# Kernel optimization log

Hardware: AMD Instinct MI355X
Metric: run time of the kernel (lower is better)

The kernel has to match this reference:

```python
"""Hybrid post-norm (DeepNorm) decoder layer with adaLN conditioning.

Sub-layer 1 (token mixing): differential attention (NoPE, causal) and a chunkwise mLSTM
matrix memory run in parallel on the same adaLN-modulated input. Each branch is projected
to D_MODEL, the branches are merged by per-channel sigmoid gates, and a single output
projection follows.
Sub-layer 2 (channel mixing): PEER product-key retrieval over N_KEYS^2 single-neuron experts.
Each sub-layer: h = LN(x)*(1+scale)+shift ; x <- LN_affine(ALPHA*x + gate*sublayer(h)).

Inputs:  x (BATCH, SEQ, D_MODEL), c (BATCH, D_MODEL), plus the parameters in setup_inputs().
Output:  (BATCH, SEQ, D_MODEL)
"""
import math
import jax, jax.numpy as jnp
from jax import lax
import numpy as np

D_MODEL = 1024
BATCH = 32
SEQ = 2048
DEPTH = 1

DA_HEADS = 8
DA_DK = 64
DA_DV = 2 * DA_DK
Q_BLOCK = 128
ML_HEADS = 4
ML_DK = 128
ML_DV = 256
ML_CHUNK = 128
CONV_K = 4
PEER_HEADS = 8
PEER_TOPK = 16
N_KEYS = 128
N_EXPERTS = N_KEYS * N_KEYS
PEER_DKEY = 128
PEER_CHUNK = 128

DA_QK_W = DA_HEADS * 2 * DA_DK
DA_V_W = DA_HEADS * DA_DV
ML_QK_W = ML_HEADS * ML_DK
ML_V_W = ML_HEADS * ML_DV
IN_SIZES = (DA_QK_W, DA_QK_W, DA_V_W, ML_QK_W, ML_QK_W, ML_V_W, ML_V_W,
            ML_HEADS, ML_HEADS, D_MODEL, D_MODEL)
IN_W = sum(IN_SIZES)

ALPHA = (2 * DEPTH) ** 0.25
BETA = (8 * DEPTH) ** -0.25
LN_EPS = 1e-5


def _split_cols(z, sizes):
    idx = np.cumsum(np.array(sizes))[:-1].tolist()
    return jnp.split(z, idx, axis=-1)


def _layer_norm(x):
    xf = x.astype(jnp.float32)
    mu = jnp.mean(xf, axis=-1, keepdims=True)
    var = jnp.mean(jnp.square(xf - mu), axis=-1, keepdims=True)
    return ((xf - mu) * lax.rsqrt(var + LN_EPS)).astype(x.dtype)


def _rms_norm(x, g):
    xf = x.astype(jnp.float32)
    y = xf * lax.rsqrt(jnp.mean(jnp.square(xf), axis=-1, keepdims=True) + LN_EPS)
    return y * g.astype(jnp.float32)


def _causal_depthwise_conv(x, w, b):
    C = x.shape[-1]
    y = lax.conv_general_dilated(x, w[:, None, :].astype(x.dtype), window_strides=(1,),
                                 padding=[(CONV_K - 1, 0)],
                                 dimension_numbers=('NWC', 'WIO', 'NWC'),
                                 feature_group_count=C)
    return y + b


def _diff_attention(q, k, v, lam, subln_g, lambda_init):
    dtype = v.dtype
    q = jnp.transpose(q, (0, 2, 3, 1, 4))
    k = jnp.transpose(k, (0, 2, 3, 1, 4))
    v = jnp.transpose(v, (0, 2, 1, 3)).astype(jnp.float32)
    S = q.shape[3]
    lamf = lam.astype(jnp.float32)
    lam_val = (jnp.exp(jnp.sum(lamf[0] * lamf[1])) - jnp.exp(jnp.sum(lamf[2] * lamf[3]))
               + lambda_init)
    scale = DA_DK ** -0.5
    outs = []
    for blk in range(S // Q_BLOCK):
        q0 = blk * Q_BLOCK
        kend = q0 + Q_BLOCK
        qb = q[:, :, :, q0:kend]
        kb = k[:, :, :, :kend]
        s = jnp.einsum('bhmqd,bhmkd->bhmqk', qb, kb).astype(jnp.float32) * scale
        mask = jnp.arange(kend)[None, :] <= (q0 + jnp.arange(Q_BLOCK))[:, None]
        p = jax.nn.softmax(jnp.where(mask, s, -jnp.inf), axis=-1)
        a = p[:, :, 0] - lam_val * p[:, :, 1]
        outs.append(jnp.einsum('bhqk,bhkd->bhqd', a, v[:, :, :kend]))
    o = jnp.concatenate(outs, axis=2)
    o = _rms_norm(o, subln_g) * (1.0 - lambda_init)
    B = o.shape[0]
    return jnp.transpose(o, (0, 2, 1, 3)).reshape(B, S, DA_HEADS * DA_DV).astype(dtype)


def _mlstm(q, k, v, i_pre, f_pre, norm_g):
    dtype = v.dtype
    B, S, H, _ = q.shape
    L = ML_CHUNK
    NC = S // L
    q = q.astype(jnp.float32)
    k = k.astype(jnp.float32) * (ML_DK ** -0.5)
    v = v.astype(jnp.float32)
    ig = i_pre.astype(jnp.float32)
    lf = jax.nn.log_sigmoid(f_pre.astype(jnp.float32))

    def to_chunks(t):
        return jnp.transpose(t.reshape(B, NC, L, H, t.shape[-1]), (1, 0, 3, 2, 4))

    def g_chunks(t):
        return jnp.transpose(t.reshape(B, NC, L, H), (1, 0, 3, 2))

    causal = jnp.tril(jnp.ones((L, L), dtype=bool))

    def step(carry, inp):
        C, n, m = carry
        qc, kc, vc, ic, fc = inp
        b = jnp.cumsum(fc, axis=-1)
        Dm = b[..., :, None] - b[..., None, :] + ic[..., None, :]
        Dm = jnp.where(causal, Dm, -jnp.inf)
        m_inter = b + m[..., None]
        m_t = jnp.maximum(m_inter, jnp.max(Dm, axis=-1))
        W = jnp.exp(Dm - m_t[..., None])
        P = W * jnp.einsum('bhtd,bhsd->bhts', qc, kc)
        inter = jnp.exp(m_inter - m_t)
        num = (jnp.einsum('bhts,bhsv->bhtv', P, vc)
               + inter[..., None] * jnp.einsum('bhvd,bhtd->bhtv', C, qc))
        nq = jnp.sum(P, axis=-1) + inter * jnp.einsum('bhd,bhtd->bht', n, qc)
        h = num / jnp.maximum(jnp.abs(nq), jnp.exp(-m_t))[..., None]
        m_new = m_t[..., -1]
        decay = jnp.exp(b[..., -1] + m - m_new)
        w_s = jnp.exp(b[..., -1:] - b + ic - m_new[..., None])
        C_new = decay[..., None, None] * C + jnp.einsum('bhsv,bhsd->bhvd', vc * w_s[..., None], kc)
        n_new = decay[..., None] * n + jnp.einsum('bhs,bhsd->bhd', w_s, kc)
        return (C_new, n_new, m_new), h

    init = (jnp.zeros((B, H, ML_DV, ML_DK), jnp.float32),
            jnp.zeros((B, H, ML_DK), jnp.float32),
            jnp.zeros((B, H), jnp.float32))
    _, hs = lax.scan(step, init, (to_chunks(q), to_chunks(k), to_chunks(v), g_chunks(ig), g_chunks(lf)))
    h = jnp.transpose(hs, (1, 0, 3, 2, 4)).reshape(B, S, H, ML_DV)
    h = _rms_norm(h, norm_g.reshape(H, ML_DV))
    return h.reshape(B, S, H * ML_DV).astype(dtype)


def _peer(h, w_q, sub_keys, u_tab, v_tab):
    B, S, D = h.shape
    T = B * S
    ht = h.reshape(T, D)
    q = (ht @ w_q).reshape(T, PEER_HEADS, 2, PEER_DKEY // 2)
    s = jnp.einsum('thpd,pnd->thpn', q, sub_keys).astype(jnp.float32)
    sv, si = lax.top_k(s, PEER_TOPK)
    cand = (sv[:, :, 0, :, None] + sv[:, :, 1, None, :]).reshape(T, PEER_HEADS, PEER_TOPK * PEER_TOPK)
    cv, ci = lax.top_k(cand, PEER_TOPK)
    i1 = jnp.take_along_axis(si[:, :, 0], ci // PEER_TOPK, axis=-1)
    i2 = jnp.take_along_axis(si[:, :, 1], ci % PEER_TOPK, axis=-1)
    eidx = i1 * N_KEYS + i2
    g = jax.nn.softmax(cv, axis=-1)
    nch = T // PEER_CHUNK

    def expert_block(args):
        hc, ec, gc = args
        uc = u_tab[ec]
        act = jax.nn.gelu(jnp.einsum('cd,chkd->chk', hc, uc), approximate=False)
        vc = v_tab[ec]
        return jnp.einsum('chk,chkd->cd', (gc * act).astype(hc.dtype), vc)

    out = lax.map(expert_block, (ht.reshape(nch, PEER_CHUNK, D),
                                 eidx.reshape(nch, PEER_CHUNK, PEER_HEADS, PEER_TOPK),
                                 g.reshape(nch, PEER_CHUNK, PEER_HEADS, PEER_TOPK)))
    return out.reshape(B, S, D)


def setup_inputs(seed: int = 0) -> dict:
    key = jax.random.key(seed)
    ks = jax.random.split(key, 26)
    f32 = jnp.float32
    nrm = lambda k, shape, s: jax.random.normal(k, shape, f32) * s
    gain = lambda k, shape: 1.0 + 0.02 * jax.random.normal(k, shape, f32)
    b_if = jnp.stack([0.1 * jax.random.normal(ks[4], (DEPTH, ML_HEADS), f32),
                      jnp.linspace(3.0, 6.0, ML_HEADS, dtype=f32)[None, :]
                      + 0.1 * jax.random.normal(ks[5], (DEPTH, ML_HEADS), f32)], axis=1)
    return {
        "x": nrm(ks[0], (BATCH, SEQ, D_MODEL), 1.0),
        "c": nrm(ks[1], (BATCH, D_MODEL), 1.0),
        "w_ada": nrm(ks[2], (DEPTH, D_MODEL, 6 * D_MODEL), 0.5 * D_MODEL ** -0.5),
        "b_ada": nrm(ks[3], (DEPTH, 6 * D_MODEL), 0.02),
        "w_in": nrm(ks[6], (DEPTH, D_MODEL, IN_W), D_MODEL ** -0.5),
        "b_if": b_if,
        "conv_w": nrm(ks[7], (DEPTH, CONV_K, 2 * ML_QK_W), CONV_K ** -0.5),
        "conv_b": nrm(ks[8], (DEPTH, 2 * ML_QK_W), 0.02),
        "da_lambda": nrm(ks[9], (DEPTH, 4, DA_DK), 0.1),
        "da_subln_g": gain(ks[10], (DEPTH, DA_DV)),
        "ml_norm_g": gain(ks[11], (DEPTH, ML_V_W)),
        "w_br_attn": nrm(ks[12], (DEPTH, DA_V_W, D_MODEL), BETA * DA_V_W ** -0.5),
        "w_br_mlstm": nrm(ks[13], (DEPTH, ML_V_W, D_MODEL), BETA * ML_V_W ** -0.5),
        "w_out": nrm(ks[14], (DEPTH, D_MODEL, D_MODEL), BETA * D_MODEL ** -0.5),
        "ln1_g": gain(ks[15], (DEPTH, D_MODEL)),
        "ln1_b": nrm(ks[16], (DEPTH, D_MODEL), 0.02),
        "peer_wq": nrm(ks[17], (DEPTH, D_MODEL, PEER_HEADS * PEER_DKEY), D_MODEL ** -0.5),
        "peer_keys": nrm(ks[18], (DEPTH, 2, N_KEYS, PEER_DKEY // 2), (PEER_DKEY // 2) ** -0.5),
        "peer_u": nrm(ks[19], (DEPTH, N_EXPERTS, D_MODEL), D_MODEL ** -0.5),
        "peer_v": nrm(ks[20], (DEPTH, N_EXPERTS, D_MODEL), BETA * PEER_HEADS ** -0.5),
        "ln2_g": gain(ks[21], (DEPTH, D_MODEL)),
        "ln2_b": nrm(ks[22], (DEPTH, D_MODEL), 0.02),
    }


def reference(x, c, w_ada, b_ada, w_in, b_if, conv_w, conv_b, da_lambda, da_subln_g,
              ml_norm_g, w_br_attn, w_br_mlstm, w_out, ln1_g, ln1_b, peer_wq, peer_keys,
              peer_u, peer_v, ln2_g, ln2_b):
    B, S, D = x.shape
    for l in range(DEPTH):
        mod = jax.nn.silu(c) @ w_ada[l] + b_ada[l]
        sh1, sc1, gt1, sh2, sc2, gt2 = jnp.split(mod[:, None, :], 6, axis=-1)

        h = _layer_norm(x) * (1.0 + sc1) + sh1
        z = h @ w_in[l]
        (da_q, da_k, da_v, ml_q, ml_k, ml_v, ml_o, ml_i, ml_f,
         g_attn, g_ml) = _split_cols(z, IN_SIZES)
        qk = jax.nn.silu(_causal_depthwise_conv(jnp.concatenate([ml_q, ml_k], axis=-1),
                                                conv_w[l], conv_b[l]))
        ml_q, ml_k = jnp.split(qk, 2, axis=-1)
        lambda_init = 0.8 - 0.6 * math.exp(-0.3 * l)
        ya = _diff_attention(da_q.reshape(B, S, DA_HEADS, 2, DA_DK),
                             da_k.reshape(B, S, DA_HEADS, 2, DA_DK),
                             da_v.reshape(B, S, DA_HEADS, DA_DV),
                             da_lambda[l], da_subln_g[l], lambda_init)
        ym = _mlstm(ml_q.reshape(B, S, ML_HEADS, ML_DK),
                    ml_k.reshape(B, S, ML_HEADS, ML_DK),
                    ml_v.reshape(B, S, ML_HEADS, ML_DV),
                    ml_i + b_if[l, 0], ml_f + b_if[l, 1], ml_norm_g[l])
        ym = ym * jax.nn.sigmoid(ml_o)
        y = (jax.nn.sigmoid(g_attn) * (ya @ w_br_attn[l])
             + jax.nn.sigmoid(g_ml) * (ym @ w_br_mlstm[l]))
        x = _layer_norm(ALPHA * x + gt1 * (y @ w_out[l])) * ln1_g[l] + ln1_b[l]

        h = _layer_norm(x) * (1.0 + sc2) + sh2
        yf = _peer(h, peer_wq[l], peer_keys[l], peer_u[l], peer_v[l])
        x = _layer_norm(ALPHA * x + gt2 * yf) * ln2_g[l] + ln2_b[l]
    return x
```

## Files before the change

kernel.hip:

```cpp
#include <hip/hip_runtime.h>
#include <hip/hip_bf16.h>
#include <cstdio>
#include <cstdint>
#include <cmath>

#define LAS __attribute__((address_space(3)))
#define GAS __attribute__((address_space(1)))
typedef unsigned short bf16_t;
typedef short bf16x8 __attribute__((ext_vector_type(8)));
typedef short s16x4 __attribute__((ext_vector_type(4)));
typedef float f32x2 __attribute__((ext_vector_type(2)));
typedef float f32x4 __attribute__((ext_vector_type(4)));
typedef float f32x16 __attribute__((ext_vector_type(16)));
typedef unsigned u32x2 __attribute__((ext_vector_type(2)));
typedef unsigned u32x4 __attribute__((ext_vector_type(4)));
typedef __bf16 bf16x2_t __attribute__((ext_vector_type(2)));
#define DI __device__ __forceinline__

constexpr int BATCH = 32, SEQ = 2048, DM = 1024, TOK = BATCH * SEQ;
constexpr int NZ = 6144;
constexpr int ZC_Q = 0, ZC_K = 1024, ZC_V = 2048, ZC_MQ = 3072, ZC_MK = 3584, ZC_MV = 4096, ZC_MO = 5120;
constexpr int NGATE = 2048;
constexpr int NIN = 8192;
constexpr int IN_W = 8200;
// ... 44 lines not shown
DI unsigned tr_read_addr(unsigned lane, unsigned c, unsigned ks, unsigned t) {
    const unsigned h = lane >> 5, blk = (lane >> 4) & 1, q = (lane & 15) >> 2, p = lane & 3;
    return off_b(16 * ks + 8 * h + 4 * t + q, 4 * c + 2 * blk + (p >> 1)) + 8 * (p & 1);
}
DI unsigned tr_base(unsigned lane, unsigned t) { const unsigned h = lane >> 5, blk = (lane >> 4) & 1, q = (lane & 15) >> 2, p = lane & 3, cl = 2 * blk + (p >> 1);
    return 256u * (8 * h + 4 * t + q) + 16u * (cl ^ (2 * h + t)) + 8u * (p & 1); }
#define OPAQUE(x) asm volatile("" : "+v"(x))
#define OPAQUE(x) asm volatile("" : "+v"(x))
typedef short v4i16_t __attribute__((ext_vector_type(4)));
DI s16x4 tr_read(const LAS unsigned char* p) { return __builtin_bit_cast(s16x4, __builtin_amdgcn_ds_read_tr16_b64_v4i16((LAS v4i16_t*)p)); }
DI bf16x8 cat8(s16x4 lo, s16x4 hi) { return __builtin_shufflevector(lo, hi, 0, 1, 2, 3, 4, 5, 6, 7); }
namespace pg8 {
#define PG8_LAS __attribute__((address_space(3)))
typedef unsigned short bf16_t;
typedef short bf16x8 __attribute__((ext_vector_type(8)));
typedef float f32x4 __attribute__((ext_vector_type(4)));
typedef unsigned u32x4 __attribute__((ext_vector_type(4)));
constexpr int BM = 256, BK = 64, HALF = 128, HTB = HALF * BK * 2  , STAGE_BYTES = 8 * HTB, NXCD = 8, WGM = 8;

__host__ __device__ __forceinline__ int lds_byte(int r, int c) { const int st = (r >> 4) * 2 + (c >> 5), rr = r & 15, cc = c & 31, ob = rr * 64 + cc * 2; return st * 1024 + (ob ^ (((ob >> 9) & 1) << 5)); }
__host__ __device__ __forceinline__ void stage_rc(int b, int& R, int& C) { const int st = b / 1024, sb = b % 1024, swz = sb ^ (((sb >> 9) & 1) << 5); R = (st >> 1) * 16 + swz / 64; C = (st & 1) * 32 + (swz % 64) / 2; }
__host__ __device__ __forceinline__ int perm32(int rho) { const int n = rho >> 4, i = rho & 15; return 8 * (i >> 2) + 4 * n + (i & 3); }

struct Unit { int pm, pn; };
struct Gemm { const bf16_t* A; const bf16_t* Bt; int M, N, K, lda, ldb; };

struct StaticOrder {
    int nM, nN, nwg, G, c;
    __host__ __device__ void init(int M, int N, int G_, int c_) { nM = M / BM; nN = N / BM; nwg = nM * nN; G = G_; c = c_; }
    __host__ __device__ bool next(int i, Unit& u) const {
        const long L = (long)i * G + c; if (L >= nwg) return false;
        int wgid = (int)L; { const int q = nwg / NXCD, r = nwg % NXCD, xcd = wgid % NXCD, off = wgid / NXCD; wgid = (xcd < r ? xcd * (q + 1) : r * (q + 1) + (xcd - r) * q) + off; }
        const int nig = WGM * nN, gid = wgid / nig, fm = gid * WGM, gsz = (nM - fm) < WGM ? (nM - fm) : WGM;
        u.pm = fm + ((wgid % nig) % gsz); u.pn = (wgid % nig) / gsz; return true;
    }
    __device__ __forceinline__ void a_ready(const Unit&) const {}
    __device__ __forceinline__ void done(const Unit&) const {}
};

template <class Epi, class Sched, bool ALIGN_EPI = false, bool SP2 = false>
__device__ __forceinline__ void gemm_phase(PG8_LAS unsigned char* lds, const Gemm g, const Sched& S, const Epi& E) {
    const int tid = threadIdx.x, wid = __builtin_amdgcn_readfirstlane(tid >> 6), lane = tid & 63, wr = wid >> 2, wc = wid & 3, fr = lane & 15, fq = lane >> 4;
    const int K = g.K, nt = K / BK;
    unsigned voffA[2], voffB[2];
#pragma unroll
    for (int i = 0; i < 2; ++i) { int R, C; stage_rc(tid * 16 + i * 8192, R, C); const int Rb = Epi::PERM ? ((R & ~31) + perm32(R & 31)) : R;
        voffA[i] = (unsigned)(R * g.lda + C) * 2u; voffB[i] = (unsigned)(Rb * g.ldb + C) * 2u; }
    const size_t kstep = (size_t)(BK * 2);
    const size_t hstepA = (size_t)HALF * g.lda * 2, hstepB = (size_t)HALF * g.ldb * 2;
    const size_t tstepA = 2 * hstepA, tstepB = 2 * hstepB;
    const unsigned ldsw = (unsigned)wid * 1024u;
    const int aoff = lds_byte(wr * 64 + fr, fq * 8), boff = lds_byte(wc * 32 + fr, fq * 8);
#define PG8_SA(b, h) (((b) * 2 + (h)) * HTB)
#define PG8_SB(b, h) ((4 + (b) * 2 + (h)) * HTB)
#define PG8_STAGE(bufoff, gbase, voff) do { _Pragma("unroll") for (int _i = 0; _i < 2; ++_i) \
        __builtin_amdgcn_global_load_lds((const unsigned*)((const char*)(gbase) + (voff)[_i]), (PG8_LAS unsigned*)(lds + (bufoff) + ldsw + _i * 8192), 16, 0, 0); } while (0)
#define PG8_LDA(dst, b, h) do { _Pragma("unroll") for (int m = 0; m < 4; ++m) _Pragma("unroll") for (int k = 0; k < 2; ++k) dst[m][k] = *(const PG8_LAS bf16x8*)(lds + PG8_SA(b, h) + aoff + m * 2048 + k * 1024); } while (0)
#define PG8_LDB(dst, b, h) do { _Pragma("unroll") for (int n = 0; n < 2; ++n) _Pragma("unroll") for (int k = 0; k < 2; ++k) dst[n][k] = *(const PG8_LAS bf16x8*)(lds + PG8_SB(b, h) + boff + n * 2048 + k * 1024); } while (0)
#define PG8_MMA(ai, bj, At, Bt) do { __builtin_amdgcn_s_setprio(1); _Pragma("unroll") for (int m = 0; m < 4; ++m) _Pragma("unroll") for (int n = 0; n < 2; ++n) _Pragma("unroll") for (int k = 0; k < 2; ++k) \
        acc[ai][bj][m][n] = __builtin_amdgcn_mfma_f32_16x16x32_bf16(Bt[n][k], At[m][k], acc[ai][bj][m][n], 0, 0, 0); __builtin_amdgcn_s_setprio(0); } while (0)
#define PG8_WAIT_V(n) asm volatile("s_waitcnt vmcnt(" #n ")" ::: "memory")
#define PG8_WAIT_L(n) asm volatile("s_waitcnt lgkmcnt(" #n ")" ::: "memory")
#define PG8_BAR __builtin_amdgcn_s_barrier()
#define PG8_SCHED __builtin_amdgcn_sched_barrier(0)
    Unit cur, nxt; int ui = 0;
    if (!S.next(0, cur)) return;
    f32x4 acc[2][2][4][2];
#pragma unroll
    for (int a = 0; a < 2; ++a)
#pragma unroll
        for (int b = 0; b < 2; ++b)
#pragma unroll
            for (int m = 0; m < 4; ++m)
#pragma unroll
                for (int n = 0; n < 2; ++n) acc[a][b][m][n] = (f32x4){0.f, 0.f, 0.f, 0.f};
    bf16x8 At[4][2], B0[2][2], B1[2][2];
    const char* cA = (const char*)g.A + (size_t)cur.pm * tstepA; const char* cB = (const char*)g.Bt + (size_t)cur.pn * tstepB;
    S.a_ready(cur);
    if constexpr (SP2) {
        PG8_STAGE(PG8_SB(0, 0), cB, voffB); PG8_STAGE(PG8_SB(0, 1), cB + hstepB, voffB); PG8_STAGE(PG8_SA(0, 0), cA, voffA); PG8_STAGE(PG8_SA(0, 1), cA + hstepA, voffA);
        if (wr == 1) PG8_BAR;
        PG8_WAIT_V(2); PG8_BAR;
        PG8_STAGE(PG8_SB(1, 0), cB + kstep, voffB); PG8_STAGE(PG8_SA(1, 0), cA + kstep, voffA); PG8_STAGE(PG8_SB(1, 1), cB + hstepB + kstep, voffB);
        PG8_WAIT_V(6); PG8_BAR;
    } else {
        PG8_STAGE(PG8_SB(0, 0), cB, voffB); PG8_STAGE(PG8_SA(0, 0), cA, voffA); PG8_STAGE(PG8_SB(0, 1), cB + hstepB, voffB); PG8_STAGE(PG8_SA(0, 1), cA + hstepA, voffA);
        if (wr == 1) PG8_BAR;
        PG8_WAIT_V(4); PG8_BAR;
        PG8_STAGE(PG8_SB(1, 0), cB + kstep, voffB); PG8_STAGE(PG8_SA(1, 0), cA + kstep, voffA); PG8_STAGE(PG8_SB(1, 1), cB + hstepB + kstep, voffB);
        PG8_WAIT_V(6); PG8_BAR;
    }
    for (;;) {
        const bool has_next = S.next(ui + 1, nxt);
        const char* nA = has_next ? (const char*)g.A + (size_t)nxt.pm * tstepA : cA; const char* nB = has_next ? (const char*)g.Bt + (size_t)nxt.pn * tstepB : cB;
        for (int t = 0; t < nt; t += 2) {
            const bool last = (t == nt - 2);
            const char* a1 = cA + (size_t)(t + 1) * kstep;
            const char* a2 = last ? nA : cA + (size_t)(t + 2) * kstep; const char* b2 = last ? nB : cB + (size_t)(t + 2) * kstep;
            const char* a3 = a2 + kstep; const char* b3 = b2 + kstep;
            if (last && has_next) S.a_ready(nxt);
            if constexpr (SP2) {
            PG8_LDB(B0, 0, 0); PG8_LDB(B1, 0, 1); PG8_SCHED; PG8_LDA(At, 0, 0); PG8_STAGE(PG8_SA(1, 1), a1 + hstepA, voffA);
            PG8_WAIT_V(8); PG8_WAIT_L(0); PG8_BAR; PG8_MMA(0, 0, At, B0); PG8_MMA(0, 1, At, B1); PG8_BAR; PG8_SCHED;
            PG8_LDA(At, 0, 1); PG8_STAGE(PG8_SB(0, 0), b2, voffB); PG8_STAGE(PG8_SB(0, 1), b2 + hstepB, voffB); PG8_STAGE(PG8_SA(0, 0), a2, voffA);
            PG8_WAIT_V(8); PG8_WAIT_L(0); PG8_BAR; PG8_MMA(1, 0, At, B0); PG8_MMA(1, 1, At, B1); PG8_BAR; PG8_SCHED;
            PG8_LDB(B0, 1, 0); PG8_LDB(B1, 1, 1); PG8_SCHED; PG8_LDA(At, 1, 0); PG8_STAGE(PG8_SA(0, 1), a2 + hstepA, voffA);
            PG8_WAIT_V(8); PG8_WAIT_L(0); PG8_BAR; PG8_MMA(0, 0, At, B0); PG8_MMA(0, 1, At, B1); PG8_BAR; PG8_SCHED;
            PG8_LDA(At, 1, 1); PG8_STAGE(PG8_SB(1, 0), b3, voffB); PG8_STAGE(PG8_SB(1, 1), b3 + hstepB, voffB); PG8_STAGE(PG8_SA(1, 0), a3, voffA);
            PG8_WAIT_V(8); PG8_WAIT_L(0); PG8_BAR; PG8_MMA(1, 0, At, B0); PG8_MMA(1, 1, At, B1); PG8_BAR; PG8_SCHED;
            } else {
            PG8_LDB(B0, 0, 0); PG8_SCHED; PG8_LDA(At, 0, 0); PG8_STAGE(PG8_SA(1, 1), a1 + hstepA, voffA);
            PG8_WAIT_L(8); PG8_BAR; PG8_WAIT_L(0); PG8_MMA(0, 0, At, B0); PG8_BAR; PG8_SCHED;
            PG8_LDB(B1, 0, 1); PG8_STAGE(PG8_SB(0, 0), b2, voffB);
            PG8_BAR; PG8_WAIT_L(0); PG8_MMA(0, 1, At, B1); PG8_BAR;
            PG8_LDA(At, 0, 1); PG8_STAGE(PG8_SA(0, 0), a2, voffA);
            PG8_BAR; PG8_WAIT_L(0); PG8_MMA(1, 0, At, B0); PG8_BAR; PG8_SCHED;
            PG8_STAGE(PG8_SB(0, 1), b2 + hstepB, voffB);
            PG8_WAIT_V(6); PG8_BAR; PG8_MMA(1, 1, At, B1); PG8_BAR;
            PG8_LDB(B0, 1, 0); PG8_SCHED; PG8_LDA(At, 1, 0); PG8_STAGE(PG8_SA(0, 1), a2 + hstepA, voffA);
            PG8_WAIT_L(8); PG8_BAR; PG8_WAIT_L(0); PG8_MMA(0, 0, At, B0); PG8_BAR; PG8_SCHED;
            PG8_LDB(B1, 1, 1); PG8_STAGE(PG8_SB(1, 0), b3, voffB);
            PG8_BAR; PG8_WAIT_L(0); PG8_MMA(0, 1, At, B1); PG8_BAR;
            PG8_LDA(At, 1, 1); PG8_STAGE(PG8_SA(1, 0), a3, voffA);
            PG8_BAR; PG8_WAIT_L(0); PG8_MMA(1, 0, At, B0); PG8_BAR; PG8_SCHED;
            PG8_STAGE(PG8_SB(1, 1), b3 + hstepB, voffB);
            PG8_WAIT_V(6); PG8_BAR; PG8_MMA(1, 1, At, B1); PG8_BAR;
            }
        }
        if constexpr (ALIGN_EPI) { if (wr == 0) PG8_BAR; }
        if constexpr (!Epi::AFTER_DRAIN) { E(acc, cur, wr, wc, fr, fq); S.done(cur); }
        if (!has_next) break;
#pragma unroll
        for (int a = 0; a < 2; ++a)
#pragma unroll
            for (int b = 0; b < 2; ++b)
#pragma unroll
                for (int m = 0; m < 4; ++m)
#pragma unroll
                    for (int n = 0; n < 2; ++n) acc[a][b][m][n] = (f32x4){0.f, 0.f, 0.f, 0.f};
        cur = nxt; cA = nA; cB = nB; ++ui;
        if constexpr (ALIGN_EPI) { if (wr == 1) PG8_BAR; }
    }
    PG8_WAIT_V(0);
    if constexpr (!ALIGN_EPI) { if (wr == 0) PG8_BAR; }
    PG8_BAR;
    if constexpr (Epi::AFTER_DRAIN) { E.fused(acc, cur, wr, wc, fr, fq, lds, wid, lane); S.done(cur); }
#undef PG8_SA
#undef PG8_SB
#undef PG8_STAGE
#undef PG8_LDA
#undef PG8_LDB
#undef PG8_MMA
#undef PG8_WAIT_V
#undef PG8_WAIT_L
#undef PG8_BAR
#undef PG8_SCHED
}
}
namespace pg8 {
struct EpiZ {
    static constexpr bool PERM = true, AFTER_DRAIN = false;
    bf16_t* Z; bf16_t* G;
    __device__ __forceinline__ void operator()(const f32x4 (&acc)[2][2][4][2], const Unit& u, int wr, int wc, int fr, int fq) const {
        const int row0 = u.pm * BM + wr * 64 + fr, colt = u.pn * BM; const bool gate = colt >= NZ;
        bf16_t* base = gate ? G : Z; const int ld = gate ? NGATE : NZ; const int col0 = (gate ? colt - NZ : colt) + wc * 32 + 8 * fq;
#pragma unroll
        for (int ai = 0; ai < 2; ++ai)
#pragma unroll
            for (int m = 0; m < 4; ++m) { bf16_t* rowp = base + (size_t)(row0 + ai * HALF + m * 16) * ld + col0;
#pragma unroll
                for (int bj = 0; bj < 2; ++bj) { f32x4 v0 = acc[ai][bj][m][0], v1 = acc[ai][bj][m][1];
                    if (gate) {
#pragma unroll
                        for (int e = 0; e < 4; ++e) { v0[e] = sigmoidf_(v0[e]); v1[e] = sigmoidf_(v1[e]); } }
                    ::u32x4 w; w.x = pk2(v0[0], v0[1]); w.y = pk2(v0[2], v0[3]); w.z = pk2(v1[0], v1[1]); w.w = pk2(v1[2], v1[3]);
                    *(::u32x4*)(rowp + bj * HALF) = w; } }
    }
};
template <bool FIRST> struct EpiGate {
    static constexpr bool PERM = true, AFTER_DRAIN = false;
    const bf16_t* G; bf16_t* Y;
    __device__ __forceinline__ void operator()(const f32x4 (&acc)[2][2][4][2], const Unit& u, int wr, int wc, int fr, int fq) const {
        const int row0 = u.pm * BM + wr * 64 + fr, col0 = u.pn * BM + wc * 32 + 8 * fq;
#pragma unroll
        for (int ai = 0; ai < 2; ++ai)
#pragma unroll
            for (int m = 0; m < 4; ++m) { const size_t row = (size_t)(row0 + ai * HALF + m * 16);
#pragma unroll
                for (int bj = 0; bj < 2; ++bj) { const f32x4 v0 = acc[ai][bj][m][0], v1 = acc[ai][bj][m][1];
                    const ::u32x4 g = *(const ::u32x4*)(G + row * NGATE + col0 + bj * HALF);
                    float o[8] = { bf_lo(g.x) * v0[0], bf_hi(g.x) * v0[1], bf_lo(g.y) * v0[2], bf_hi(g.y) * v0[3], bf_lo(g.z) * v1[0], bf_hi(g.z) * v1[1], bf_lo(g.w) * v1[2], bf_hi(g.w) * v1[3] };
                    bf16_t* yp = Y + row * DM + col0 + bj * HALF;
                    if (!FIRST) { const ::u32x4 y = *(const ::u32x4*)yp;
                        o[0] += bf_lo(y.x); o[1] += bf_hi(y.x); o[2] += bf_lo(y.y); o[3] += bf_hi(y.y); o[4] += bf_lo(y.z); o[5] += bf_hi(y.z); o[6] += bf_lo(y.w); o[7] += bf_hi(y.w); }
                    ::u32x4 w; w.x = pk2(o[0], o[1]); w.y = pk2(o[2], o[3]); w.z = pk2(o[4], o[5]); w.w = pk2(o[6], o[7]);
                    *(::u32x4*)yp = w; } }
    }
};
struct EpiR {
    static constexpr bool PERM = true, AFTER_DRAIN = false;
    const float* X; const float* MOD; float* R;
    __device__ __forceinline__ void operator()(const f32x4 (&acc)[2][2][4][2], const Unit& u, int wr, int wc, int fr, int fq) const {
        const int row0 = u.pm * BM + wr * 64 + fr, col0 = u.pn * BM + wc * 32 + 8 * fq;
        const float* gt = MOD + (size_t)((u.pm * BM) / SEQ) * MODW + 2 * DM;
        f32x4 g[2][2];
#pragma unroll
        for (int bj = 0; bj < 2; ++bj) { g[bj][0] = *(const f32x4*)(gt + col0 + bj * HALF); g[bj][1] = *(const f32x4*)(gt + col0 + bj * HALF + 4); }
#pragma unroll
        for (int ai = 0; ai < 2; ++ai)
#pragma unroll
            for (int m = 0; m < 4; ++m) { const size_t off = (size_t)(row0 + ai * HALF + m * 16) * DM + col0;
#pragma unroll
                for (int bj = 0; bj < 2; ++bj) {
                    const f32x4 x0 = *(const f32x4*)(X + off + bj * HALF), x1 = *(const f32x4*)(X + off + bj * HALF + 4);
                    *(f32x4*)(R + off + bj * HALF) = x0 * ALPHA_RES + g[bj][0] * acc[ai][bj][m][0];
                    *(f32x4*)(R + off + bj * HALF + 4) = x1 * ALPHA_RES + g[bj][1] * acc[ai][bj][m][1]; } }
    }
};
struct EpiStore {
    static constexpr bool PERM = true, AFTER_DRAIN = false;
    bf16_t* O;
    __device__ __forceinline__ void operator()(const f32x4 (&acc)[2][2][4][2], const Unit& u, int wr, int wc, int fr, int fq) const {
        const int row0 = u.pm * BM + wr * 64 + fr, col0 = u.pn * BM + wc * 32 + 8 * fq;
#pragma unroll
        for (int ai = 0; ai < 2; ++ai)
#pragma unroll
            for (int m = 0; m < 4; ++m) { bf16_t* rowp = O + (size_t)(row0 + ai * HALF + m * 16) * DM + col0;
#pragma unroll
                for (int bj = 0; bj < 2; ++bj) { const f32x4 v0 = acc[ai][bj][m][0], v1 = acc[ai][bj][m][1];
                    ::u32x4 w; w.x = pk2(v0[0], v0[1]); w.y = pk2(v0[2], v0[3]); w.z = pk2(v1[0], v1[1]); w.w = pk2(v1[2], v1[3]);
                    *(::u32x4*)(rowp + bj * HALF) = w; } }
    }
};
}
namespace datt {
constexpr int KROW = 144;
constexpr int KBUF = 64 * KROW, VBUF = 64 * 256, LDS_K = 0, LDS_V = 2 * KBUF, LDS_ST = LDS_V + 2 * VBUF, STROW = 272, ST_WAVE = 32 * STROW, LDS_BYTES = LDS_ST + 8 * ST_WAVE;
DI unsigned vrow(unsigned key) { return (key & ~12u) | ((key & 4u) << 1) | ((key & 8u) >> 1); }

template <bool DRY> DI void attn_unit(LAS unsigned char* lds, bf16_t* Z, const float* lam, const float* subln_g, int b, int h, int qb) {
    int tid_o = threadIdx.x; OPAQUE(tid_o); const int tid = tid_o, lane = tid & 63, r32 = lane & 31, hi = lane >> 5; const int wid = __builtin_amdgcn_readfirstlane(tid >> 6);
    const size_t rowbase = (size_t)b * SEQ;
    const int q_first = qb * 256 + wid * 32, q_me = q_first + r32;
    float lam_val;
    { const float p1 = lam[lane] * lam[64 + lane], p2 = lam[128 + lane] * lam[192 + lane]; lam_val = __expf(wave_sum(p1)) - __expf(wave_sum(p2)) + LAMBDA_INIT; }
    const int NT = 4 * (qb + 1);
    const int k_key = tid >> 3, k_ch = tid & 7;
    const int v_key0 = tid >> 4, v_ch = tid & 15;
    const unsigned tb0 = LDS_V + tr_base(lane, 0), tb1 = LDS_V + tr_base(lane, 1); unsigned q64 = ((lane & 15) >> 2) << 6;
    const unsigned kb = LDS_K + r32 * KROW + hi * 16;
#pragma unroll
    for (int m = 0; m < 2; ++m) {
        bf16x8 qf[4];
        { const bf16_t* qp = Z + (rowbase + q_me) * NZ + ZC_Q + h * 128 + m * 64 + 8 * hi;
// ... 585 lines not shown
        unsigned nloc = b.st[0], nx = b.st[1];
        if (nloc == 0u) { xcd_barrier_complete(bar, b.x, nloc, nx); b.st[0] = nloc; b.st[1] = nx; }
        const unsigned old = xb_add(&bar[XB_XSUB(b.x)], 1u);
        const unsigned gen = old / nloc;
        if (old + 1u == (gen + 1u) * nloc) {
            __builtin_amdgcn_fence(__ATOMIC_RELEASE, "agent");
            asm volatile("s_waitcnt vmcnt(0)" ::: "memory");
            const unsigned og = xb_add(&bar[XB_TOP], 1u);
            const unsigned tg = og / nx;
            if (og + 1u == (tg + 1u) * nx) xb_add(&bar[XB_TOPGEN], 1u);
            else XB_SPIN(xb_ld(&bar[XB_TOPGEN]) == tg, bar);
            __builtin_amdgcn_fence(__ATOMIC_ACQUIRE, "agent");
            xb_add(&bar[XB_XGEN(b.x)], 1u);
            asm volatile("s_waitcnt vmcnt(0)" ::: "memory");
        } else {
            XB_SPIN(xb_ld(&bar[XB_XGEN(b.x)]) == gen, bar);
            __builtin_amdgcn_fence(__ATOMIC_ACQUIRE, "agent");
            asm volatile("s_waitcnt vmcnt(0)" ::: "memory");
        }
    }
    __syncthreads();
}

DI void p0_transpose_item(const float* W, int ldw, int col0, bf16_t* WT, int K, int dst_row0, int kb, float scale, LAS float* scr, int lane) {
    const int k0 = 64 * kb;
#pragma unroll 8
    for (int i = 0; i < 32; ++i) { const int kk = 2 * i + (lane >> 5); scr[kk * 33 + (lane & 31)] = W[(size_t)(k0 + kk) * ldw + col0 + (lane & 31)] * scale; }
    LDS_WAIT(); asm volatile("" ::: "memory");
    const int c = lane & 7;
#pragma unroll
    for (int j = 0; j < 4; ++j) { const int n = (lane >> 3) + 8 * j; const LAS float* s = scr + (8 * c) * 33 + n;
        u32x4 o; o.x = pk2(s[0 * 33], s[1 * 33]); o.y = pk2(s[2 * 33], s[3 * 33]); o.z = pk2(s[4 * 33], s[5 * 33]); o.w = pk2(s[6 * 33], s[7 * 33]);
        *(u32x4*)(WT + (size_t)(dst_row0 + n) * K + k0 + 8 * c) = o; }
    LDS_WAIT(); asm volatile("" ::: "memory");
}


DI void p1_rows2(int m0, int m1, int lane, const float* __restrict__ xin, const float* __restrict__ MODp, bf16_t* __restrict__ H1p, float* __restrict__ GIFp, const float* __restrict__ bif, const LAS float* wif) {
    f32x4 v[2][4], scv[2][4], shv[2][4];
#pragma unroll
    for (int r = 0; r < 2; ++r) { const int m = r ? m1 : m0; const int b = m / SEQ;
        const f32x4* xr = (const f32x4*)(xin + (size_t)m * DM) + lane; const f32x4* sh = (const f32x4*)(MODp + (size_t)b * MODW) + lane; const f32x4* sc = (const f32x4*)(MODp + (size_t)b * MODW + DM) + lane;
#pragma unroll
        for (int j = 0; j < 4; ++j) { v[r][j] = xr[64 * j]; scv[r][j] = sc[64 * j]; shv[r][j] = sh[64 * j]; } }
#pragma unroll
    for (int r = 0; r < 2; ++r) { const int m = r ? m1 : m0; float s = 0.f;
// ... 105 lines not shown
#define CSS ((float*)(ws + WS_CS))
#define H2Q ((unsigned char*)(ws + WS_H2Q))
#define SELE ((bf16_t*)(ws + WS_SELE))
#define SELG ((float*)(ws + WS_SELG))
#define PART ((float*)(ws + WS_PART))
#define COEF ((signed char*)(ws + WS_COEF))
#define H1 ((bf16_t*)(ws + WS_H1))
#define Z ((bf16_t*)(ws + WS_Z))
#define R ((float*)(ws + WS_R))
#define X1 ((float*)(ws + WS_X1))
#define H2 ((bf16_t*)(ws + WS_H2))
#define QP ((bf16_t*)(ws + WS_QP))
#define GATES ((bf16_t*)args.out)

    for (int u = tid; u < (LDS_BYTES - MISC_OFF) / 4; u += NWAVES * 64) MISC[u] = 0u;
    __syncthreads();
    XcdBarrier bar; bar.bar = ctl + CW_BAR; bar.x = 0; bar.st = nullptr;
    if (MK_N_LAUNCHES != N_PHASES) bar = xcd_barrier_post(ctl + CW_BAR, MISC + 8);
    const int lo = args.ph_lo, hi = args.ph_hi;
#ifndef PH_MASK
#define PH_MASK 0x3fff
#endif
#define IN(k) (((PH_MASK >> (k)) & 1) && lo <= (k) && (k) < hi)
#define SEAM(k) do { if (IN(k) && IN((k) + 1)) xcd_barrier(bar); } while (0)

    if (IN(0)) {
        if (vcu * NWAVES < 96 * 8) {
            LAS float* sl = (LAS float*)lds;
            for (int i = tid; i < 32 * DM; i += NWAVES * 64) sl[i] = siluf_(cvec[i]);
            __syncthreads();
            for (int it = gw; it < 96 * 8; it += NGW) {
                const int cb = it % 96, ks = it / 96, col = 64 * cb + lane;
                float acc[32];
#pragma unroll
                for (int b = 0; b < 32; ++b) acc[b] = 0.f;
#pragma unroll 4
                for (int k = 128 * ks; k < 128 * ks + 128; ++k) { const float w = w_ada[(size_t)k * MODW + col];
#pragma unroll
                    for (int b = 0; b < 32; ++b) acc[b] += sl[b * DM + k] * w; }
                const float bias = (ks == 0) ? b_ada[col] : 0.f;
#pragma unroll
                for (int b = 0; b < 32; ++b) atomicAdd(MOD + b * MODW + col, acc[b] + bias);
            }
            __syncthreads();
        }
        LAS float* scr = (LAS float*)(lds + wave * 16384);
        for (int it = gw; it < 4096 + 4 * 512; it += NGW) {
// ... 13 lines not shown
            for (int r = 0; r < 4; ++r) { const int row = row0 + r; const bool second = row >= NEXP; const int e = second ? row - NEXP : row;
                float amax = 0.f;
#pragma unroll
                for (int j = 0; j < 4; ++j) amax = fmaxf(amax, fmaxf(fmaxf(fabsf(a[r][j].x), fabsf(a[r][j].y)), fmaxf(fabsf(a[r][j].z), fabsf(a[r][j].w))));
#pragma unroll
                for (int o = 1; o < 64; o <<= 1) amax = fmaxf(amax, __shfl_xor(amax, o));
                const float inv = amax > 0.f ? 127.0f / amax : 0.f;
                u32x4 w;
#pragma unroll
                for (int j = 0; j < 4; ++j) { const int q0 = (int)rintf(a[r][j].x * inv), q1 = (int)rintf(a[r][j].y * inv), q2 = (int)rintf(a[r][j].z * inv), q3 = (int)rintf(a[r][j].w * inv);
                    w[j] = (unsigned)(q0 & 255) | ((unsigned)(q1 & 255) << 8) | ((unsigned)(q2 & 255) << 16) | ((unsigned)(q3 & 255) << 24); }
                *(u32x4*)((second ? VT8 : UT8) + (size_t)(lane >> 3) * NEXP * 128 + (size_t)e * 128 + (lane & 7) * 16) = w;
                if (lane == 0) (second ? SVS : SUS)[e] = amax * (1.0f / 127.0f); }
        }
    }
    SEAM(0);
    if (IN(1)) {
        LAS float* wif = (LAS float*)lds;
        for (int i = tid; i < 8192; i += 512) { const int k = i >> 3, j = i & 7; wif[j * 1024 + k] = w_in[(size_t)k * IN_W + NZ + j]; }
        __syncthreads();
        for (int m = gw; m < TOK; m += 2 * NGW) p1_rows2(m, m + NGW, lane, x_in, MOD, H1, GIF, b_if, wif);
    }
#if DUP1
    xcd_barrier(bar);
    if (IN(1)) {
        LAS float* wif = (LAS float*)lds;
        for (int i = tid; i < 8192; i += 512) { const int k = i >> 3, j = i & 7; wif[j * 1024 + k] = w_in[(size_t)k * IN_W + NZ + j]; }
        __syncthreads();
        for (int m = gw; m < TOK; m += 2 * NGW) p1_rows2(m, m + NGW, lane, x_in, MOD, H1, GIF, b_if, wif);
    }
#endif
    SEAM(1);
#ifndef DUP4
#define DUP4 0
#endif
#ifndef DUP6
#define DUP6 0
#endif
#ifndef DUP7
#define DUP7 0
#endif
#ifndef DUP8
#define DUP8 0
#endif
#ifndef DUP1
#define DUP1 0
#endif
// ... 12 lines not shown
            else { const int idx = id - 128, qb = 7 - idx / 256, bh = idx % 256; datt::attn_unit<false>(lds, Z, da_lambda, da_subln_g, bh >> 3, bh & 7, qb); } } }
#define P3A_DRY(QOFF) if (IN(3)) { unsigned* qhead = ctl + CW_QUEUE + (QOFF); \
        for (;;) { __syncthreads(); if (tid == 0) MISC[0] = __hip_atomic_fetch_add(qhead, 1u, RLX_AGENT); __syncthreads(); \
            const int id = (int)MISC[0]; if (id >= 2048) break; \
            { const int idx = id, qb = 7 - idx / 256, bh = idx % 256; datt::attn_unit<true>(lds, Z, da_lambda, da_subln_g, bh >> 3, bh & 7, qb); } } }
#define P3M_DRY(QOFF) if (IN(3)) { unsigned* qhead = ctl + CW_QUEUE + (QOFF); \
        for (;;) { __syncthreads(); if (tid == 0) MISC[0] = __hip_atomic_fetch_add(qhead, 1u, RLX_AGENT); __syncthreads(); \
            const int id = (int)MISC[0]; if (id >= 128) break; \
            mls::mlstm_unit<true>(lds, Z, GIF, conv_w, conv_b, ml_norm_g, id >> 2, id & 3); } }
#ifndef DRY3A
#define DRY3A 0
#endif
#ifndef DRY3M
#define DRY3M 0
#endif
    P2_BODY
#if DUP2
    SEAM(2);
    P2_BODY
#endif
    SEAM(2);
#if DRY3A
    P3A_DRY(128)
    if (IN(3)) xcd_barrier(bar);
#endif
#if DRY3M
    P3M_DRY(192)
    if (IN(3)) xcd_barrier(bar);
#endif
    P3_BODY(0)
    SEAM(3);
#if DUP23
    P2_BODY
    SEAM(2);
    P3_BODY(64)
    SEAM(3);
#endif
    if (IN(4)) {
        pg8::Gemm g{Z + ZC_Q, WA, TOK, DM, DM, NZ, DM}; pg8::StaticOrder S; S.init(TOK, DM, G, bx);
        pg8::EpiGate<true> E{GATES, H1};
        pg8::gemm_phase<pg8::EpiGate<true>, pg8::StaticOrder, true, true>(lds, g, S, E);
    }
#if DUP4
    xcd_barrier(bar);
    if (IN(4)) {
        pg8::Gemm g{Z + ZC_Q, WA, TOK, DM, DM, NZ, DM}; pg8::StaticOrder S; S.init(TOK, DM, G, bx);
        pg8::EpiGate<true> E{GATES, H1};
        pg8::gemm_phase<pg8::EpiGate<true>, pg8::StaticOrder, true, true>(lds, g, S, E);
    }
#endif
    SEAM(4);
    if (IN(5)) {
        pg8::Gemm g{Z + ZC_MV, WM, TOK, DM, DM, NZ, DM}; pg8::StaticOrder S; S.init(TOK, DM, G, bx);
        pg8::EpiGate<false> E{GATES + DM, H1};
        pg8::gemm_phase<pg8::EpiGate<false>, pg8::StaticOrder, true, true>(lds, g, S, E);
    }
    SEAM(5);
    if (IN(6)) {
        pg8::Gemm g{H1, WOUT, TOK, DM, DM, DM, DM}; pg8::StaticOrder S; S.init(TOK, DM, G, bx);
        pg8::EpiR E{x_in, MOD, R};
        pg8::gemm_phase<pg8::EpiR, pg8::StaticOrder, true, true>(lds, g, S, E);
    }
#if DUP6
    xcd_barrier(bar);
    if (IN(6)) {
        pg8::Gemm g{H1, WOUT, TOK, DM, DM, DM, DM}; pg8::StaticOrder S; S.init(TOK, DM, G, bx);
        pg8::EpiR E{x_in, MOD, R};
        pg8::gemm_phase<pg8::EpiR, pg8::StaticOrder, true, true>(lds, g, S, E);
    }
#endif
    SEAM(6);
    if (IN(7)) {
        for (int m = gw; m < TOK; m += 2 * NGW) p7_rows2(m, m + NGW, lane, R, MOD, ln1_g, ln1_b, X1, H2, H2Q, SHS);
    }
#if DUP7
    xcd_barrier(bar);
    if (IN(7)) {
        for (int m = gw; m < TOK; m += 2 * NGW) p7_rows2(m, m + NGW, lane, R, MOD, ln1_g, ln1_b, X1, H2, H2Q, SHS);
    }
#endif
    SEAM(7);
    if (IN(8)) {
        pg8::Gemm g{H2, WQ, TOK, DM, DM, DM, DM}; pg8::StaticOrder S; S.init(TOK, DM, G, bx);
        pg8::EpiStore E{QP};
        pg8::gemm_phase<pg8::EpiStore, pg8::StaticOrder, true, true>(lds, g, S, E);
    }
#if DUP8
    xcd_barrier(bar);
    if (IN(8)) {
        pg8::Gemm g{H2, WQ, TOK, DM, DM, DM, DM}; pg8::StaticOrder S; S.init(TOK, DM, G, bx);
        pg8::EpiStore E{QP};
        pg8::gemm_phase<pg8::EpiStore, pg8::StaticOrder, true, true>(lds, g, S, E);
    }
#endif
    SEAM(8);
#ifndef XBAR
#define XBAR 0
#endif
#if XBAR
    for (int xb = 0; xb < XBAR; ++xb) xcd_barrier(bar);
#endif
    if (IN(9)) {
        peer::stage_keys(lds, peer_keys);
        __syncthreads();
        for (int tile = bx; tile < TOK / 32; tile += G) peer::select_tile(lds, QP, tile * 32, SELE, SELG);
    }
    SEAM(9);
    int sx = bx % 8, sr = bx / 8, sn = (G - sx + 7) / 8;
    if (IN(10) || IN(12)) {
        __syncthreads();
        if (tid == 0) { bool phys = (MK_N_LAUNCHES != N_PHASES) && lo == 0 && hi > 10; unsigned mine = 0;
            if (phys) { for (unsigned j = 0; j < 16; ++j) { const unsigned c = xb_ld(&bar.bar[XB_XCNT(j)]); if (j < 8) { if (c == 0u) phys = false; if (j == bar.x) mine = c; } else if (c != 0u) phys = false; } }
            MISC[16] = phys ? bar.x : (unsigned)sx; MISC[17] = phys ? MISC[10] : (unsigned)sr; MISC[18] = phys ? mine : (unsigned)sn; }
        __syncthreads();
        sx = (int)MISC[16]; sr = (int)MISC[17]; sn = (int)MISC[18];
    }
    if (IN(10)) {
        for (int tile = sr; tile < TOK / 32; tile += sn) { __syncthreads(); peer::u_phase_tile(lds, tile, sx, SELE, H2Q, UT8, PART); }
    }
    SEAM(10);
    if (IN(11)) { for (int m = 4 * gw; m < TOK; m += 4 * NGW) peer::red_tokens4((size_t)m, PART, SELE, SELG, SUS, SVS, SHS, COEF, CSS); }
    SEAM(11);
    if (IN(12)) {
// ... 81 lines not shown
```

Before: 4.874 ms.

## Fuse attention and mLSTM branch GEMMs into one accumulating phase with gate ratio

```diff
diff --git a/kernel.hip b/kernel.hip
--- a/kernel.hip
+++ b/kernel.hip
@@ -90,8 +90,8 @@
 __host__ __device__ __forceinline__ void stage_rc(int b, int& R, int& C) { const int st = b / 1024, sb = b % 1024, swz = sb ^ (((sb >> 9) & 1) << 5); R = (st >> 1) * 16 + swz / 64; C = (st & 1) * 32 + (swz % 64) / 2; }
 __host__ __device__ __forceinline__ int perm32(int rho) { const int n = rho >> 4, i = rho & 15; return 8 * (i >> 2) + 4 * n + (i & 3); }
 
-struct Unit { int pm, pn; };
-struct Gemm { const bf16_t* A; const bf16_t* Bt; int M, N, K, lda, ldb; };
+struct Unit { int pm, pn, ph; };
+struct Gemm { const bf16_t* A; const bf16_t* Bt; int M, N, K, lda, ldb; long jA, jB; };
 
 struct StaticOrder {
     int nM, nN, nwg, G, c;
@@ -100,12 +100,18 @@
         const long L = (long)i * G + c; if (L >= nwg) return false;
         int wgid = (int)L; { const int q = nwg / NXCD, r = nwg % NXCD, xcd = wgid % NXCD, off = wgid / NXCD; wgid = (xcd < r ? xcd * (q + 1) : r * (q + 1) + (xcd - r) * q) + off; }
         const int nig = WGM * nN, gid = wgid / nig, fm = gid * WGM, gsz = (nM - fm) < WGM ? (nM - fm) : WGM;
-        u.pm = fm + ((wgid % nig) % gsz); u.pn = (wgid % nig) / gsz; return true;
+        u.pm = fm + ((wgid % nig) % gsz); u.pn = (wgid % nig) / gsz; u.ph = 0; return true;
     }
     __device__ __forceinline__ void a_ready(const Unit&) const {}
     __device__ __forceinline__ void done(const Unit&) const {}
 };
-
+struct StaticOrder2 {
+    StaticOrder base;
+    __host__ __device__ void init(int M, int N, int G_, int c_) { base.init(M, N, G_, c_); }
+    __host__ __device__ bool next(int i, Unit& u) const { if (!base.next(i >> 1, u)) return false; u.ph = i & 1; return true; }
+    __device__ __forceinline__ void a_ready(const Unit&) const {}
+    __device__ __forceinline__ void done(const Unit&) const {}
+};
 template <class Epi, class Sched, bool ALIGN_EPI = false, bool SP2 = false>
 __device__ __forceinline__ void gemm_phase(PG8_LAS unsigned char* lds, const Gemm g, const Sched& S, const Epi& E) {
     const int tid = threadIdx.x, wid = __builtin_amdgcn_readfirstlane(tid >> 6), lane = tid & 63, wr = wid >> 2, wc = wid & 3, fr = lane & 15, fq = lane >> 4;
@@ -143,7 +149,7 @@
 #pragma unroll
                 for (int n = 0; n < 2; ++n) acc[a][b][m][n] = (f32x4){0.f, 0.f, 0.f, 0.f};
     bf16x8 At[4][2], B0[2][2], B1[2][2];
-    const char* cA = (const char*)g.A + (size_t)cur.pm * tstepA; const char* cB = (const char*)g.Bt + (size_t)cur.pn * tstepB;
+    const char* cA = (const char*)g.A + (size_t)cur.pm * tstepA + cur.ph * g.jA; const char* cB = (const char*)g.Bt + (size_t)cur.pn * tstepB + cur.ph * g.jB;
     S.a_ready(cur);
     if constexpr (SP2) {
         PG8_STAGE(PG8_SB(0, 0), cB, voffB); PG8_STAGE(PG8_SB(0, 1), cB + hstepB, voffB); PG8_STAGE(PG8_SA(0, 0), cA, voffA); PG8_STAGE(PG8_SA(0, 1), cA + hstepA, voffA);
@@ -160,7 +166,7 @@
     }
     for (;;) {
         const bool has_next = S.next(ui + 1, nxt);
-        const char* nA = has_next ? (const char*)g.A + (size_t)nxt.pm * tstepA : cA; const char* nB = has_next ? (const char*)g.Bt + (size_t)nxt.pn * tstepB : cB;
+        const char* nA = has_next ? (const char*)g.A + (size_t)nxt.pm * tstepA + nxt.ph * g.jA : cA; const char* nB = has_next ? (const char*)g.Bt + (size_t)nxt.pn * tstepB + nxt.ph * g.jB : cB;
         for (int t = 0; t < nt; t += 2) {
             const bool last = (t == nt - 2);
             const char* a1 = cA + (size_t)(t + 1) * kstep;
@@ -196,8 +202,11 @@
             }
         }
         if constexpr (ALIGN_EPI) { if (wr == 0) PG8_BAR; }
-        if constexpr (!Epi::AFTER_DRAIN) { E(acc, cur, wr, wc, fr, fq); S.done(cur); }
+        bool keep_acc = false;
+        if constexpr (Epi::HAS_MID) { keep_acc = (cur.ph == 0) && has_next; }
+        if constexpr (!Epi::AFTER_DRAIN) { if constexpr (Epi::HAS_MID) { if (keep_acc) E.mid(acc, cur, wr, wc, fr, fq); else E(acc, cur, wr, wc, fr, fq); } else E(acc, cur, wr, wc, fr, fq); S.done(cur); }
         if (!has_next) break;
+        if (!keep_acc)
 #pragma unroll
         for (int a = 0; a < 2; ++a)
 #pragma unroll
@@ -227,7 +236,7 @@
 }
 namespace pg8 {
 struct EpiZ {
-    static constexpr bool PERM = true, AFTER_DRAIN = false;
+    static constexpr bool PERM = true, AFTER_DRAIN = false, HAS_MID = false;
     bf16_t* Z; bf16_t* G;
     __device__ __forceinline__ void operator()(const f32x4 (&acc)[2][2][4][2], const Unit& u, int wr, int wc, int fr, int fq) const {
         const int row0 = u.pm * BM + wr * 64 + fr, colt = u.pn * BM; const bool gate = colt >= NZ;
@@ -246,7 +255,7 @@
     }
 };
 template <bool FIRST> struct EpiGate {
-    static constexpr bool PERM = true, AFTER_DRAIN = false;
+    static constexpr bool PERM = true, AFTER_DRAIN = false, HAS_MID = false;
     const bf16_t* G; bf16_t* Y;
     __device__ __forceinline__ void operator()(const f32x4 (&acc)[2][2][4][2], const Unit& u, int wr, int wc, int fr, int fq) const {
         const int row0 = u.pm * BM + wr * 64 + fr, col0 = u.pn * BM + wc * 32 + 8 * fq;
@@ -266,7 +275,7 @@
     }
 };
 struct EpiR {
-    static constexpr bool PERM = true, AFTER_DRAIN = false;
+    static constexpr bool PERM = true, AFTER_DRAIN = false, HAS_MID = false;
     const float* X; const float* MOD; float* R;
     __device__ __forceinline__ void operator()(const f32x4 (&acc)[2][2][4][2], const Unit& u, int wr, int wc, int fr, int fq) const {
         const int row0 = u.pm * BM + wr * 64 + fr, col0 = u.pn * BM + wc * 32 + 8 * fq;
@@ -286,7 +295,7 @@
     }
 };
 struct EpiStore {
-    static constexpr bool PERM = true, AFTER_DRAIN = false;
+    static constexpr bool PERM = true, AFTER_DRAIN = false, HAS_MID = false;
     bf16_t* O;
     __device__ __forceinline__ void operator()(const f32x4 (&acc)[2][2][4][2], const Unit& u, int wr, int wc, int fr, int fq) const {
         const int row0 = u.pm * BM + wr * 64 + fr, col0 = u.pn * BM + wc * 32 + 8 * fq;
@@ -298,6 +307,38 @@
                 for (int bj = 0; bj < 2; ++bj) { const f32x4 v0 = acc[ai][bj][m][0], v1 = acc[ai][bj][m][1];
                     ::u32x4 w; w.x = pk2(v0[0], v0[1]); w.y = pk2(v0[2], v0[3]); w.z = pk2(v1[0], v1[1]); w.w = pk2(v1[2], v1[3]);
                     *(::u32x4*)(rowp + bj * HALF) = w; } }
+    }
+};
+struct EpiGate2 {
+    static constexpr bool PERM = true, AFTER_DRAIN = false, HAS_MID = true;
+    const bf16_t* G; bf16_t* Y;
+    __device__ __forceinline__ void mid(f32x4 (&acc)[2][2][4][2], const Unit& u, int wr, int wc, int fr, int fq) const {
+        const int row0 = u.pm * BM + wr * 64 + fr, col0 = u.pn * BM + wc * 32 + 8 * fq;
+#pragma unroll
+        for (int ai = 0; ai < 2; ++ai)
+#pragma unroll
+            for (int m = 0; m < 4; ++m) { const size_t row = (size_t)(row0 + ai * HALF + m * 16);
+#pragma unroll
+                for (int bj = 0; bj < 2; ++bj) {
+                    const ::u32x4 ga = *(const ::u32x4*)(G + row * NGATE + col0 + bj * HALF), gm = *(const ::u32x4*)(G + row * NGATE + DM + col0 + bj * HALF);
+                    f32x4& v0 = acc[ai][bj][m][0]; f32x4& v1 = acc[ai][bj][m][1];
+#define PG8_RAT(a, b) ((a) * __builtin_amdgcn_rcpf(b))
+                    v0[0] *= PG8_RAT(bf_lo(ga.x), bf_lo(gm.x)); v0[1] *= PG8_RAT(bf_hi(ga.x), bf_hi(gm.x)); v0[2] *= PG8_RAT(bf_lo(ga.y), bf_lo(gm.y)); v0[3] *= PG8_RAT(bf_hi(ga.y), bf_hi(gm.y));
+                    v1[0] *= PG8_RAT(bf_lo(ga.z), bf_lo(gm.z)); v1[1] *= PG8_RAT(bf_hi(ga.z), bf_hi(gm.z)); v1[2] *= PG8_RAT(bf_lo(ga.w), bf_lo(gm.w)); v1[3] *= PG8_RAT(bf_hi(ga.w), bf_hi(gm.w)); }
+#undef PG8_RAT
+                __builtin_amdgcn_sched_barrier(0); }
+    }
+    __device__ __forceinline__ void operator()(const f32x4 (&acc)[2][2][4][2], const Unit& u, int wr, int wc, int fr, int fq) const {
+        const int row0 = u.pm * BM + wr * 64 + fr, col0 = u.pn * BM + wc * 32 + 8 * fq;
+#pragma unroll
+        for (int ai = 0; ai < 2; ++ai)
+#pragma unroll
+            for (int m = 0; m < 4; ++m) { const size_t row = (size_t)(row0 + ai * HALF + m * 16);
+#pragma unroll
+                for (int bj = 0; bj < 2; ++bj) { const f32x4 v0 = acc[ai][bj][m][0], v1 = acc[ai][bj][m][1];
+                    const ::u32x4 g = *(const ::u32x4*)(G + row * NGATE + DM + col0 + bj * HALF);
+                    ::u32x4 w; w.x = pk2(bf_lo(g.x) * v0[0], bf_hi(g.x) * v0[1]); w.y = pk2(bf_lo(g.y) * v0[2], bf_hi(g.y) * v0[3]); w.z = pk2(bf_lo(g.z) * v1[0], bf_hi(g.z) * v1[1]); w.w = pk2(bf_lo(g.w) * v1[2], bf_hi(g.w) * v1[3]);
+                    *(::u32x4*)(Y + row * DM + col0 + bj * HALF) = w; } }
     }
 };
 }
@@ -929,6 +970,25 @@
     __syncthreads();
 }
 
+#ifndef FLATBAR
+#define FLATBAR 0
+#endif
+DI void flat_barrier(unsigned* cnt, unsigned& epoch) {
+    asm volatile("s_waitcnt vmcnt(0)" ::: "memory");
+    __syncthreads();
+    if (threadIdx.x == 0) {
+        __builtin_amdgcn_fence(__ATOMIC_RELEASE, "agent");
+        asm volatile("s_waitcnt vmcnt(0)" ::: "memory");
+        const unsigned target = (epoch + 1u) * gridDim.x;
+        xb_add(cnt, 1u);
+        unsigned sp = 0;
+        while (xb_ld(cnt) < target) { __builtin_amdgcn_s_sleep(1); if (++sp > (1u << 24)) break; }
+        __builtin_amdgcn_fence(__ATOMIC_ACQUIRE, "agent");
+        asm volatile("s_waitcnt vmcnt(0)" ::: "memory");
+    }
+    ++epoch;
+    __syncthreads();
+}
 DI void p0_transpose_item(const float* W, int ldw, int col0, bf16_t* WT, int K, int dst_row0, int kb, float scale, LAS float* scr, int lane) {
     const int k0 = 64 * kb;
 #pragma unroll 8
@@ -1080,7 +1140,13 @@
 #define PH_MASK 0x3fff
 #endif
 #define IN(k) (((PH_MASK >> (k)) & 1) && lo <= (k) && (k) < hi)
-#define SEAM(k) do { if (IN(k) && IN((k) + 1)) xcd_barrier(bar); } while (0)
+    unsigned fepoch = 0; unsigned* fcnt = ctl + CW_QUEUE + 1024;
+#if FLATBAR
+#define GBAR() flat_barrier(fcnt, fepoch)
+#else
+#define GBAR() xcd_barrier(bar)
+#endif
+#define SEAM(k) do { if (IN(k) && IN((k) + 1)) GBAR(); } while (0)
 
     if (IN(0)) {
         if (vcu * NWAVES < 96 * 8) {
@@ -1140,7 +1206,7 @@
         for (int m = gw; m < TOK; m += 2 * NGW) p1_rows2(m, m + NGW, lane, x_in, MOD, H1, GIF, b_if, wif);
     }
 #if DUP1
-    xcd_barrier(bar);
+    GBAR();
     if (IN(1)) {
         LAS float* wif = (LAS float*)lds;
         for (int i = tid; i < 8192; i += 512) { const int k = i >> 3, j = i & 7; wif[j * 1024 + k] = w_in[(size_t)k * IN_W + NZ + j]; }
@@ -1199,11 +1265,11 @@
     SEAM(2);
 #if DRY3A
     P3A_DRY(128)
-    if (IN(3)) xcd_barrier(bar);
+    if (IN(3)) GBAR();
 #endif
 #if DRY3M
     P3M_DRY(192)
-    if (IN(3)) xcd_barrier(bar);
+    if (IN(3)) GBAR();
 #endif
     P3_BODY(0)
     SEAM(3);
@@ -1214,32 +1280,18 @@
     SEAM(3);
 #endif
     if (IN(4)) {
-        pg8::Gemm g{Z + ZC_Q, WA, TOK, DM, DM, NZ, DM}; pg8::StaticOrder S; S.init(TOK, DM, G, bx);
-        pg8::EpiGate<true> E{GATES, H1};
-        pg8::gemm_phase<pg8::EpiGate<true>, pg8::StaticOrder, true, true>(lds, g, S, E);
-    }
-#if DUP4
-    xcd_barrier(bar);
-    if (IN(4)) {
-        pg8::Gemm g{Z + ZC_Q, WA, TOK, DM, DM, NZ, DM}; pg8::StaticOrder S; S.init(TOK, DM, G, bx);
-        pg8::EpiGate<true> E{GATES, H1};
-        pg8::gemm_phase<pg8::EpiGate<true>, pg8::StaticOrder, true, true>(lds, g, S, E);
-    }
-#endif
+        pg8::Gemm g{Z + ZC_Q, WA, TOK, DM, DM, NZ, DM, (long)(ZC_MV - ZC_Q) * 2, (long)(WS_WM - WS_WA)}; pg8::StaticOrder2 S; S.init(TOK, DM, G, bx);
+        pg8::EpiGate2 E{GATES, H1};
+        pg8::gemm_phase<pg8::EpiGate2, pg8::StaticOrder2, true, true>(lds, g, S, E);
+    }
     SEAM(4);
-    if (IN(5)) {
-        pg8::Gemm g{Z + ZC_MV, WM, TOK, DM, DM, NZ, DM}; pg8::StaticOrder S; S.init(TOK, DM, G, bx);
-        pg8::EpiGate<false> E{GATES + DM, H1};
-        pg8::gemm_phase<pg8::EpiGate<false>, pg8::StaticOrder, true, true>(lds, g, S, E);
-    }
-    SEAM(5);
     if (IN(6)) {
         pg8::Gemm g{H1, WOUT, TOK, DM, DM, DM, DM}; pg8::StaticOrder S; S.init(TOK, DM, G, bx);
         pg8::EpiR E{x_in, MOD, R};
         pg8::gemm_phase<pg8::EpiR, pg8::StaticOrder, true, true>(lds, g, S, E);
     }
 #if DUP6
-    xcd_barrier(bar);
+    GBAR();
     if (IN(6)) {
         pg8::Gemm g{H1, WOUT, TOK, DM, DM, DM, DM}; pg8::StaticOrder S; S.init(TOK, DM, G, bx);
         pg8::EpiR E{x_in, MOD, R};
@@ -1251,7 +1303,7 @@
         for (int m = gw; m < TOK; m += 2 * NGW) p7_rows2(m, m + NGW, lane, R, MOD, ln1_g, ln1_b, X1, H2, H2Q, SHS);
     }
 #if DUP7
-    xcd_barrier(bar);
+    GBAR();
     if (IN(7)) {
         for (int m = gw; m < TOK; m += 2 * NGW) p7_rows2(m, m + NGW, lane, R, MOD, ln1_g, ln1_b, X1, H2, H2Q, SHS);
     }
@@ -1263,7 +1315,7 @@
         pg8::gemm_phase<pg8::EpiStore, pg8::StaticOrder, true, true>(lds, g, S, E);
     }
 #if DUP8
-    xcd_barrier(bar);
+    GBAR();
     if (IN(8)) {
         pg8::Gemm g{H2, WQ, TOK, DM, DM, DM, DM}; pg8::StaticOrder S; S.init(TOK, DM, G, bx);
         pg8::EpiStore E{QP};
@@ -1275,7 +1327,7 @@
 #define XBAR 0
 #endif
 #if XBAR
-    for (int xb = 0; xb < XBAR; ++xb) xcd_barrier(bar);
+    for (int xb = 0; xb < XBAR; ++xb) GBAR();
 #endif
     if (IN(9)) {
         peer::stage_keys(lds, peer_keys);
```

Result: no change. 4.828 ms (-0.9%).
